# Performance work log

Measured on AMD Instinct MI355X. Metric: run time of the kernel, lower is better.

Reference implementation:

```python
import jax, jax.numpy as jnp
from jax import lax
import numpy as np

D_MODEL = 2048
BATCH = 4
SEQ = 8192
DEPTH = 1

MIX_WIDTH = D_MODEL
NSA_HEAD_DIM = 64
NSA_HEADS = (MIX_WIDTH // 2) // NSA_HEAD_DIM
NSA_KV_HEADS = max(1, NSA_HEADS // 4)
NSA_GROUP = NSA_HEADS // NSA_KV_HEADS
NSA_WIDTH = NSA_HEADS * NSA_HEAD_DIM
NSA_KV_WIDTH = NSA_KV_HEADS * NSA_HEAD_DIM
CMP_LEN = 32
CMP_STRIDE = 16
CMP_HIDDEN = 128
SLC_BLOCK = 64
SLC_TOPK = 16
SLC_LOCAL = 2
WINDOW = 512
NSA_QBLOCK = 64
SLC_FORCE_SCORE = 1e4
NEG_INF = -1e30
RET_HEADS = 8
RET_WIDTH = MIX_WIDTH - NSA_WIDTH
RET_V_DIM = RET_WIDTH // RET_HEADS
RET_QK_DIM = RET_V_DIM
RET_CHUNK = 128
IN_SIZES = (NSA_WIDTH,) + (NSA_KV_WIDTH,) * 6 + (3 * NSA_HEADS, RET_HEADS * RET_QK_DIM, RET_HEADS * RET_QK_DIM, RET_WIDTH, RET_WIDTH)
IN_WIDTH = NSA_WIDTH + 6 * NSA_KV_WIDTH + 3 * NSA_HEADS + 2 * RET_HEADS * RET_QK_DIM + 2 * RET_WIDTH
PEER_HEADS = 8
PEER_N_KEYS = 128
PEER_EXPERTS = PEER_N_KEYS * PEER_N_KEYS
PEER_TOPK = 16
PEER_QUERY_DIM = 256
PEER_CHUNK = 128
EPS = 1e-6


F32 = jnp.float32


def rmsnorm(x, g):
    xf = x.astype(F32)
    y = xf * lax.rsqrt(jnp.mean(xf * xf, axis=-1, keepdims=True) + EPS)
    return (y * g.astype(F32)).astype(x.dtype)


def alibi_slopes(n):
    return jnp.exp2(-8.0 * (jnp.arange(n, dtype=F32) + 1.0) / n)


def split_cols(a, sizes):
    idx = []
    acc = 0
    for s in sizes[:-1]:
        acc += s
        idx.append(acc)
    return jnp.split(a, idx, axis=-1)


def nsa_compress(k, pe, w1, w2, idx):
    B, n_cmp, L = k.shape[0], idx.shape[0], idx.shape[1]
    blk = k[:, idx] + pe[:, None, :]
    blk = jnp.swapaxes(blk, 2, 3).reshape(B, n_cmp, NSA_KV_HEADS, L * NSA_HEAD_DIM)
    out = jax.nn.gelu(blk @ w1) @ w2
    return jnp.swapaxes(out, 1, 2)


def nsa_attention(q, kc, vc, ks, vs, kw, vw, gates, pe_k, pe_v, ck_w1, ck_w2, cv_w1, cv_w2):
    B, S = q.shape[0], q.shape[1]
    G, R, dk, QB = NSA_KV_HEADS, NSA_GROUP, NSA_HEAD_DIM, NSA_QBLOCK
    scale = dk ** -0.5
    dt = q.dtype
    n_cmp = (S - CMP_LEN) // CMP_STRIDE + 1
    cmp_idx = np.arange(n_cmp)[:, None] * CMP_STRIDE + np.arange(CMP_LEN)[None, :]
    cmp_end = jnp.asarray(cmp_idx[:, -1], jnp.int32)
    Kc = nsa_compress(kc, pe_k, ck_w1, ck_w2, cmp_idx)
    Vc = nsa_compress(vc, pe_v, cv_w1, cv_w2, cmp_idx)
    n_slc = S // SLC_BLOCK
    top_n = min(SLC_TOPK, n_slc)
    slc_start = np.arange(n_slc) * SLC_BLOCK
    overlap = jnp.asarray(((cmp_idx[:, :1] < slc_start[None, :] + SLC_BLOCK)
                           & (cmp_idx[:, -1:] >= slc_start[None, :])).astype(np.float32))
    Ks = ks.reshape(B, n_slc, SLC_BLOCK, G, dk).transpose(0, 3, 1, 2, 4)
    Vs = vs.reshape(B, n_slc, SLC_BLOCK, G, dk).transpose(0, 3, 1, 2, 4)
    Kw = jnp.pad(kw, ((0, 0), (WINDOW, 0), (0, 0), (0, 0)))
    Vw = jnp.pad(vw, ((0, 0), (WINDOW, 0), (0, 0), (0, 0)))
    slopes = alibi_slopes(NSA_HEADS).reshape(G, R)[:, :, None, None]
    nqb = S // QB
    qb = q.reshape(B, nqb, QB, G, R, dk).transpose(1, 0, 3, 4, 2, 5)
    gb = gates.reshape(B, nqb, QB, G, R, 3).transpose(1, 0, 3, 4, 2, 5)
    b_ix = jnp.arange(B)[:, None, None, None]
    g_ix = jnp.arange(G)[None, :, None, None]
    blk_ids = jnp.arange(n_slc)
    in_blk = jnp.arange(SLC_BLOCK)
    win_off = jnp.arange(WINDOW + QB)

    def query_block(args):
        i, qi, gi = args
        t = i * QB + jnp.arange(QB)
        d_c = t[:, None] - cmp_end[None, :]
        valid_c = d_c >= 0
        s_c = jnp.einsum('bgrqd,bgnd->bgrqn', qi, Kc).astype(F32) * scale - slopes * d_c.astype(F32)
        p_c = jnp.where(valid_c, jax.nn.softmax(jnp.where(valid_c, s_c, NEG_INF), axis=-1), 0.0)
        o_c = jnp.einsum('bgrqn,bgnd->bgrqd', p_c.astype(dt), Vc)
        imp = jnp.einsum('bgrqn,nm->bgqm', p_c, overlap)
        back = (t // SLC_BLOCK)[:, None] - blk_ids[None, :]
        valid_s = back >= 0
        forced = valid_s & ((blk_ids[None, :] == 0) | (back < SLC_LOCAL))
        imp = jnp.where(forced, SLC_FORCE_SCORE, jnp.where(valid_s, imp, -1.0))
        _, sel = lax.top_k(imp, top_n)
        K_sel = Ks[b_ix, g_ix, sel].reshape(B, G, QB, top_n * SLC_BLOCK, dk)
        V_sel = Vs[b_ix, g_ix, sel].reshape(B, G, QB, top_n * SLC_BLOCK, dk)
        pos_s = (sel[..., None] * SLC_BLOCK + in_blk).reshape(B, G, QB, top_n * SLC_BLOCK)
        d_s = (t[None, None, :, None] - pos_s)[:, :, None]
        s_s = jnp.einsum('bgrqd,bgqkd->bgrqk', qi, K_sel).astype(F32) * scale - slopes * d_s.astype(F32)
        p_s = jax.nn.softmax(jnp.where(d_s >= 0, s_s, NEG_INF), axis=-1)
        o_s = jnp.einsum('bgrqk,bgqkd->bgrqd', p_s.astype(dt), V_sel)
        K_w = lax.dynamic_slice_in_dim(Kw, i * QB, WINDOW + QB, axis=1)
        V_w = lax.dynamic_slice_in_dim(Vw, i * QB, WINDOW + QB, axis=1)
        pos_w = i * QB - WINDOW + win_off
        d_w = t[:, None] - pos_w[None, :]
        valid_w = (d_w >= 0) & (d_w < WINDOW) & (pos_w[None, :] >= 0)
        s_w = jnp.einsum('bgrqd,bkgd->bgrqk', qi, K_w).astype(F32) * scale - slopes * d_w.astype(F32)
        p_w = jax.nn.softmax(jnp.where(valid_w, s_w, NEG_INF), axis=-1)
        o_w = jnp.einsum('bgrqk,bkgd->bgrqd', p_w.astype(dt), V_w)
        gw = jax.nn.sigmoid(gi.astype(F32))
        o = gw[..., 0:1] * o_c + gw[..., 1:2] * o_s + gw[..., 2:3] * o_w
        return o.astype(dt)

    out = lax.map(query_block, (jnp.arange(nqb), qb, gb))
    return out.transpose(1, 0, 4, 2, 3, 5).reshape(B, S, NSA_HEADS, dk)


def retention(q, k, v, gate, g_out):
    B, S = q.shape[0], q.shape[1]
    H, dk, dv, C = RET_HEADS, RET_QK_DIM, RET_V_DIM, RET_CHUNK
    nC = S // C
    dt = q.dtype
    lg = jnp.log1p(-jnp.exp2(-5.0 - jnp.arange(H, dtype=F32)))
    pos = jnp.arange(C, dtype=F32)
    diff = pos[:, None] - pos[None, :]
    intra_decay = jnp.where(diff >= 0, jnp.exp(lg[:, None, None] * jnp.maximum(diff, 0.0)), 0.0)
    k_decay = jnp.exp(lg[:, None] * (C - 1.0 - pos))
    q_decay = jnp.exp(lg[:, None] * (pos + 1.0))
    chunk_decay = jnp.exp(lg * C)

    def to_chunks(a):
        return a.reshape(B, nC, C, H, a.shape[-1]).transpose(0, 3, 1, 2, 4).astype(F32)

    qc = to_chunks(q)
    kc = to_chunks(k) * (dk ** -0.5)
    vc = to_chunks(v)
    att = jnp.einsum('bhncd,bhnsd->bhncs', qc, kc) * intra_decay[:, None]
    o_intra = jnp.einsum('bhncs,bhnse->bhnce', att, vc)
    kv = jnp.einsum('bhncd,bhnce->nbhde', kc * k_decay[:, None, :, None], vc)

    def step(state, kv_n):
        return state * chunk_decay[None, :, None, None] + kv_n, state

    _, r_prev = lax.scan(step, jnp.zeros((B, H, dk, dv), F32), kv)
    o_cross = jnp.einsum('bhncd,nbhde->bhnce', qc * q_decay[:, None, :, None], r_prev)
    o = (o_intra + o_cross).transpose(0, 2, 3, 1, 4).reshape(B, S, H, dv)
    mu = jnp.mean(o, axis=-1, keepdims=True)
    var = jnp.mean(jnp.square(o - mu), axis=-1, keepdims=True)
    y = (o - mu) * lax.rsqrt(var + EPS) * g_out.astype(F32)
    return (jax.nn.silu(gate.astype(F32)) * y.reshape(B, S, H * dv)).astype(dt)


def peer_ffn(h, w_q, sub_keys, w_u, w_v):
    B, S, D = h.shape
    T = B * S
    K = PEER_TOPK
    dt = h.dtype
    hf = h.reshape(T, D)
    q = (hf @ w_q).reshape(T, PEER_HEADS, 2, PEER_QUERY_DIM // 2)
    s_half = jnp.einsum('thpd,hpkd->thpk', q, sub_keys).astype(F32)
    v_half, i_half = lax.top_k(s_half, K)
    cand_s = (v_half[:, :, 0, :, None] + v_half[:, :, 1, None, :]).reshape(T, PEER_HEADS, K * K)
    cand_i = (i_half[:, :, 0, :, None] * PEER_N_KEYS + i_half[:, :, 1, None, :]).reshape(T, PEER_HEADS, K * K)
    top_s, pick = lax.top_k(cand_s, K)
    experts = jnp.take_along_axis(cand_i, pick, axis=-1)
    gates = jax.nn.softmax(top_s, axis=-1)
    n_chunks = T // PEER_CHUNK
    E = PEER_HEADS * K

    def chunk(args):
        hc, ec, gc = args
        a = jnp.einsum('cd,ced->ce', hc, w_u[ec]).astype(F32)
        coef = (gc * jax.nn.gelu(a)).astype(dt)
        return jnp.einsum('ce,ced->cd', coef, w_v[ec])

    out = lax.map(chunk, (hf.reshape(n_chunks, PEER_CHUNK, D),
                          experts.reshape(n_chunks, PEER_CHUNK, E),
                          gates.reshape(n_chunks, PEER_CHUNK, E)))
    return out.reshape(B, S, D).astype(dt)


def setup_inputs(seed: int = 0) -> dict:
    key = jax.random.key(seed)
    ks = jax.random.split(key, 24)
    L = DEPTH

    def nrm(k, shape, s):
        return jax.random.normal(k, shape, F32) * s

    return {
        "x": nrm(ks[0], (BATCH, SEQ, D_MODEL), 1.0),
        "c": nrm(ks[1], (BATCH, D_MODEL), 1.0),
        "w_ada": nrm(ks[2], (L, D_MODEL, 6 * D_MODEL), 0.5 * D_MODEL ** -0.5),
        "b_ada": nrm(ks[3], (L, 6 * D_MODEL), 0.01),
        "g_norm_mix": 1.0 + nrm(ks[4], (L, D_MODEL), 0.02),
        "g_norm_ffn": 1.0 + nrm(ks[5], (L, D_MODEL), 0.02),
        "g_norm_final": 1.0 + nrm(ks[6], (D_MODEL,), 0.02),
        "w_in": nrm(ks[7], (L, D_MODEL, IN_WIDTH), D_MODEL ** -0.5),
        "cmp_pe_k": nrm(ks[8], (L, CMP_LEN, NSA_HEAD_DIM), 0.1),
        "cmp_pe_v": nrm(ks[9], (L, CMP_LEN, NSA_HEAD_DIM), 0.1),
        "cmp_k_w1": nrm(ks[10], (L, CMP_LEN * NSA_HEAD_DIM, CMP_HIDDEN), (CMP_LEN * NSA_HEAD_DIM) ** -0.5),
        "cmp_k_w2": nrm(ks[11], (L, CMP_HIDDEN, NSA_HEAD_DIM), CMP_HIDDEN ** -0.5),
        "cmp_v_w1": nrm(ks[12], (L, CMP_LEN * NSA_HEAD_DIM, CMP_HIDDEN), (CMP_LEN * NSA_HEAD_DIM) ** -0.5),
# ... rest of the reference not shown
```

## Files before the change

### kernel.hip

```cpp
#include <hip/hip_runtime.h>
#include <hip/hip_cooperative_groups.h>
#include <stdint.h>
#include <cstdio>
#include <cstring>
namespace cg = cooperative_groups;

#define DEV __device__ __forceinline__
typedef unsigned short bf16_t;
typedef short bf16x8 __attribute__((ext_vector_type(8)));
typedef float f32x4 __attribute__((ext_vector_type(4)));
typedef unsigned u32x4 __attribute__((ext_vector_type(4)));
typedef unsigned u32x2 __attribute__((ext_vector_type(2)));

constexpr int D = 2048, NB = 4, S = 8192, T = NB * S;
constexpr int LDY = 6784;
constexpr int LDT = T + 192;
constexpr int C_QA = 0, C_KC = 1024, C_VC = 1280, C_KS = 1536, C_VS = 1792, C_KW = 2048, C_VW = 2304,
              C_QR = 2560, C_KR = 3584, C_VR = 4608, C_GR = 5632, C_GA = 6656;
constexpr int R_VS = 0, R_VW = 256, R_KR = 512, R_VR = 1536, NYT = 2560;
constexpr int LDS_BYTES = 73728;
constexpr float LOG2E = 1.4426950408889634f;

struct Params {
  const float *x, *c, *w_ada, *b_ada, *g_mix, *g_ffn, *g_final, *w_in, *pe_k, *pe_v, *ck_w1, *ck_w2, *cv_w1, *cv_w2,
// ... 42 lines not shown
  bool ok = true;
  if (mode == 1) {
    if (n < 2560) sc = n;
    else if (n < 6656) sc = n + 48;
    else if (n < 6704) sc = n - 6656 + 2560;
    else { sc = 0; ok = false; }
  }
#pragma unroll
  for (int i = 0; i < 16; ++i) {
    const int kk = ty + 4 * i;
    tile[kk * 65 + tx] = ok ? src[(size_t)(k0 + kk) * ld_src + sc] : 0.f;
  }
  __syncthreads();
  const int nn = tid >> 2, kc = (tid & 3) * 16;
  unsigned w[8];
#pragma unroll
  for (int j = 0; j < 8; ++j) w[j] = pk_bf16(tile[(kc + 2 * j) * 65 + nn], tile[(kc + 2 * j + 1) * 65 + nn]);
  u32x4* d = (u32x4*)(dst + (size_t)(n0 + nn) * Kdim + k0 + kc);
  d[0] = (u32x4){w[0], w[1], w[2], w[3]};
  d[1] = (u32x4){w[4], w[5], w[6], w[7]};
  __syncthreads();
}

DEV void convert_unit(const float* __restrict__ src, bf16_t* __restrict__ dst, int unit) {
  const int tid = threadIdx.x;
#pragma unroll
  for (int i = 0; i < 4; ++i) {
    const size_t e = (size_t)unit * 8192 + i * 2048 + tid * 8;
    const f32x4 a = *(const f32x4*)(src + e), b = *(const f32x4*)(src + e + 4);
    *(u32x4*)(dst + e) = (u32x4){pk_bf16(a[0], a[1]), pk_bf16(a[2], a[3]), pk_bf16(b[0], b[1]), pk_bf16(b[2], b[3])};
  }
}

typedef float f32x2v __attribute__((ext_vector_type(2)));
DEV unsigned pk4_fp8(float a, float b, float c, float d) {
  int w = __builtin_amdgcn_cvt_pk_fp8_f32(a, b, 0, false);
  w = __builtin_amdgcn_cvt_pk_fp8_f32(c, d, w, true);
  return (unsigned)w;
}
DEV void convert_unit_fp8(const float* __restrict__ src, unsigned char* __restrict__ dst, int unit, float scale) {
  const int tid = threadIdx.x;
#pragma unroll
  for (int i = 0; i < 2; ++i) {
    const size_t e = (size_t)unit * 8192 + i * 4096 + tid * 16;
    f32x4 a[4];
#pragma unroll
    for (int j = 0; j < 4; ++j) a[j] = *(const f32x4*)(src + e + 4 * j) * scale;
    *(u32x4*)(dst + e) = (u32x4){pk4_fp8(a[0][0], a[0][1], a[0][2], a[0][3]), pk4_fp8(a[1][0], a[1][1], a[1][2], a[1][3]),
                                 pk4_fp8(a[2][0], a[2][1], a[2][2], a[2][3]), pk4_fp8(a[3][0], a[3][1], a[3][2], a[3][3])};
  }
}
constexpr float U8_SCALE = 64.0f, V8_SCALE = 4.0f;

DEV void phase0(const Params& p, char* lds) {
  float* fl = (float*)lds;
  const int tid = threadIdx.x;
  constexpr int U_MOD = 768, U_WIN = 106 * 32, U_W1 = 128, U_W2 = 4, U_CB = 32;
  constexpr int TOT = U_MOD + U_WIN + U_W1 + U_W2 + U_CB;
  for (int u0 = blockIdx.x; u0 < TOT; u0 += gridDim.x) {
    int u = u0;
    if (u < U_MOD) {
      const int colblk = u % 48, ks = u / 48;
      for (int i = tid; i < 512; i += 256) {
        const int b = i >> 7, k = i & 127;
        const float cv = p.c[b * D + ks * 128 + k];
        fl[i] = cv * sigmoidf_(cv);
      }
      __syncthreads();
      const int col = colblk * 256 + tid;
      float a0 = 0, a1 = 0, a2 = 0, a3 = 0;
      const float* wp = p.w_ada + (size_t)(ks * 128) * 12288 + col;
#pragma unroll 8
      for (int k = 0; k < 128; ++k) {
        const float w = wp[(size_t)k * 12288];
        a0 += fl[k] * w; a1 += fl[128 + k] * w; a2 += fl[256 + k] * w; a3 += fl[384 + k] * w;
      }
      float* mp = p.mod_part + (size_t)ks * 4 * 12288 + col;
      mp[0] = a0; mp[12288] = a1; mp[2 * 12288] = a2; mp[3 * 12288] = a3;
      __syncthreads();
      continue;
    }
    u -= U_MOD;
    if (u < U_WIN) { transpose_tile(p.w_in, 6704, 1, p.WinT, 2048, (u >> 5) * 64, (u & 31) * 64, fl); continue; }
    u -= U_WIN;
    if (u < U_W1) {
      const int kv = u >> 6, r = u & 63;
      transpose_tile(kv ? p.cv_w1 : p.ck_w1, 128, 0, p.w1T + (size_t)kv * 128 * 2048, 2048, (r >> 5) * 64, (r & 31) * 64, fl);
      continue;
    }
    u -= U_W1;
    if (u < U_W2) {
      const int kv = u >> 1, r = u & 1;
      transpose_tile(kv ? p.cv_w2 : p.ck_w2, 64, 0, p.w2T + (size_t)kv * 64 * 128, 128, 0, r * 64, fl);
      continue;
    }
    u -= U_W2;
    if (u < U_CB) {
      const int kv = u >> 4, ks = u & 15, j = tid & 127, half = tid >> 7;
      const float* pe = kv ? p.pe_v : p.pe_k;
      const float* w1 = kv ? p.cv_w1 : p.ck_w1;
      const int i0 = ks * 128 + half * 64;
      float a = 0.f;
#pragma unroll 8
      for (int i = 0; i < 64; ++i) a += pe[i0 + i] * w1[(size_t)(i0 + i) * 128 + j];
      p.cbias[(kv * 32 + ks * 2 + half) * 128 + j] = a;
      continue;
    }
  }
}

DEV void phase1(const Params& p) {
  const int tid = threadIdx.x;
  for (int u = blockIdx.x; u < 192; u += gridDim.x) {
    const int idx = u * 256 + tid;
    const int col = idx % 12288;
    float a = p.b_ada[col];
#pragma unroll
    for (int ks = 0; ks < 16; ++ks) a += p.mod_part[(size_t)ks * 4 * 12288 + idx];
    p.mod[idx] = a;
  }
}

DEV void rms_mod_phase(const float* __restrict__ xin, const float* __restrict__ g, const float* __restrict__ mod, int shift_idx,
                       int scale_idx, bf16_t* __restrict__ dst) {
  const int lane = threadIdx.x & 63, wid = threadIdx.x >> 6;
  for (int u = blockIdx.x; u < T / 4; u += gridDim.x) {
    const int tok = u * 4 + wid, b = tok / S;
    const float* xr = xin + (size_t)tok * D;
    f32x4 v[8];
    float ss = 0.f;
#pragma unroll
    for (int i = 0; i < 8; ++i) {
      v[i] = *(const f32x4*)(xr + i * 256 + lane * 4);
      ss += v[i][0] * v[i][0] + v[i][1] * v[i][1] + v[i][2] * v[i][2] + v[i][3] * v[i][3];
    }
    ss = wave_sum(ss);
    const float rstd = rsqrtf(ss * (1.0f / D) + 1e-6f);
    const float* sh = mod + (size_t)b * 12288 + shift_idx * D;
    const float* sc = mod + (size_t)b * 12288 + scale_idx * D;
#pragma unroll
    for (int i = 0; i < 8; ++i) {
      const int col = i * 256 + lane * 4;
      const f32x4 gg = *(const f32x4*)(g + col), s1 = *(const f32x4*)(sc + col), s0 = *(const f32x4*)(sh + col);
      float y[4];
#pragma unroll
      for (int j = 0; j < 4; ++j) y[j] = v[i][j] * rstd * gg[j] * (1.0f + s1[j]) + s0[j];
      *(u32x2*)(dst + (size_t)tok * D + col) = (u32x2){pk_bf16(y[0], y[1]), pk_bf16(y[2], y[3])};
    }
  }
}

constexpr int GL = 72;
template <class Epi>
DEV void gemm_phase(const bf16_t* __restrict__ A, const bf16_t* __restrict__ Bt, int M, int N, int K, char* lds, const Epi& epi) {
  bf16_t* sbuf = (bf16_t*)lds;
  const int ntn = N / 128, ntm = M / 128, nk = K / 64;
  const int xcd = blockIdx.x & 7, jb = blockIdx.x >> 3, bpx = (gridDim.x + 7 - xcd) >> 3;
  const int nsgn = (ntn + 7) >> 3, nsuper = (ntm >> 3) * nsgn;
  for (int sidx = xcd; sidx < nsuper; sidx += 8)
  for (int jj = jb; jj < 64; jj += bpx) {
    const int tm = (sidx / nsgn) * 8 + (jj >> 3), tn = (sidx % nsgn) * 8 + (jj & 7);
    if (tn >= ntn) continue;
    const int tid = opaque_tid(), lane = tid & 63, wid = tid >> 6, wm = wid >> 1, wn = wid & 1, lr = lane & 15, quad = lane >> 4;
    const int srow = tid >> 3, skc = (tid & 7) * 8;
    const bf16_t* Ag = A + (size_t)(tm * 128 + srow) * K + skc;
    const bf16_t* Bg = Bt + (size_t)(tn * 128 + srow) * K + skc;
    f32x4 acc[4][4];
#pragma unroll
    for (int i = 0; i < 4; ++i)
#pragma unroll
      for (int j = 0; j < 4; ++j) acc[i][j] = (f32x4){0.f, 0.f, 0.f, 0.f};
    u32x4 xa[4], xb[4], ya[4], yb[4];
#define G_LOAD(ra, rb, kt) do { _Pragma("unroll") for (int i = 0; i < 4; ++i) { \
      ra[i] = *(const u32x4*)(Ag + (size_t)(32 * i) * K + (kt) * 64); rb[i] = *(const u32x4*)(Bg + (size_t)(32 * i) * K + (kt) * 64); } } while (0)
#define G_STORE(ra, rb, buf) do { bf16_t* nA_ = sbuf + (buf) * (256 * GL); _Pragma("unroll") for (int i = 0; i < 4; ++i) { \
      *(u32x4*)(nA_ + (srow + 32 * i) * GL + skc) = ra[i]; *(u32x4*)(nA_ + 128 * GL + (srow + 32 * i) * GL + skc) = rb[i]; } } while (0)
#define G_COMPUTE(buf) do { const bf16_t* cA = sbuf + (buf) * (256 * GL); const bf16_t* cB = cA + 128 * GL; \
      _Pragma("unroll") for (int ks = 0; ks < 2; ++ks) { bf16x8 af[4], bfr[4]; \
        _Pragma("unroll") for (int i = 0; i < 4; ++i) { af[i] = ld8(cA + (wm * 64 + i * 16 + lr) * GL + ks * 32 + quad * 8); \
                                                      bfr[i] = ld8(cB + (wn * 64 + i * 16 + lr) * GL + ks * 32 + quad * 8); } \
        _Pragma("unroll") for (int i = 0; i < 4; ++i) _Pragma("unroll") for (int j = 0; j < 4; ++j) acc[i][j] = mfma16(af[i], bfr[j], acc[i][j]); \
        __builtin_amdgcn_sched_barrier(0); } } while (0)
    G_LOAD(xa, xb, 0);
    G_STORE(xa, xb, 0);
    G_LOAD(xa, xb, 1);
    G_LOAD(ya, yb, 2);
    __syncthreads();
    for (int kt = 0; kt < nk; kt += 2) {
      G_COMPUTE(0);
      G_STORE(xa, xb, 1);
      if (kt + 3 < nk) G_LOAD(xa, xb, kt + 3);
      __syncthreads();
      G_COMPUTE(1);
      if (kt + 2 < nk) G_STORE(ya, yb, 0);
      if (kt + 4 < nk) G_LOAD(ya, yb, kt + 4);
      __syncthreads();
    }
#undef G_LOAD
#undef G_STORE
#undef G_COMPUTE
    float* sC = (float*)lds;
    if (epi.rowmajor(tn)) {
#pragma unroll
      for (int i = 0; i < 4; ++i)
#pragma unroll
        for (int j = 0; j < 4; ++j)
#pragma unroll
          for (int r = 0; r < 4; ++r) sC[(wm * 64 + i * 16 + quad * 4 + r) * 132 + wn * 64 + j * 16 + lr] = acc[i][j][r];
      __syncthreads();
      epi(tm, tn, sC);
      __syncthreads();
    }
    if (epi.transposed(tn)) {
#pragma unroll
      for (int i = 0; i < 4; ++i)
#pragma unroll
        for (int j = 0; j < 4; ++j) *(f32x4*)(sC + (wn * 64 + j * 16 + lr) * 132 + wm * 64 + i * 16 + quad * 4) = acc[i][j];
      __syncthreads();
      epi.store_t(tm, tn, sC);
      __syncthreads();
    }
  }
}

struct Epi1 {
  bf16_t* Y; bf16_t* YT;
  DEV bool rowmajor(int tn) const { return !((tn == 14 || tn == 15) || (tn == 18 || tn == 19) || (tn >= 36 && tn < 44)); }
  DEV bool transposed(int tn) const { return (tn == 14 || tn == 15) || (tn == 18 || tn == 19) || (tn >= 28 && tn < 44); }
  DEV void operator()(int tm, int tn, const float* sC) const {
    const int tid = threadIdx.x;
#pragma unroll
    for (int i = 0; i < 8; ++i) {
      const int idx = tid + 256 * i, row = idx >> 4, c8 = idx & 15;
      const f32x4 a = *(const f32x4*)(sC + row * 132 + c8 * 8), b = *(const f32x4*)(sC + row * 132 + c8 * 8 + 4);
      *(u32x4*)(Y + (size_t)(tm * 128 + row) * LDY + tn * 128 + c8 * 8) =
          (u32x4){pk_bf16(a[0], a[1]), pk_bf16(a[2], a[3]), pk_bf16(b[0], b[1]), pk_bf16(b[2], b[3])};
    }
  }
  DEV void store_t(int tm, int tn, const float* sCT) const {
    const int tid = threadIdx.x;
    int r0;
    if (tn == 14 || tn == 15) r0 = R_VS + (tn - 14) * 128;
    else if (tn == 18 || tn == 19) r0 = R_VW + (tn - 18) * 128;
    else if (tn < 36) r0 = R_KR + (tn - 28) * 128;
    else r0 = R_VR + (tn - 36) * 128;
#pragma unroll
    for (int i = 0; i < 8; ++i) {
      const int idx = tid + 256 * i, col = idx >> 4, ch = idx & 15;
      const f32x4 a = *(const f32x4*)(sCT + col * 132 + ch * 8), b = *(const f32x4*)(sCT + col * 132 + ch * 8 + 4);
      *(u32x4*)(YT + (size_t)(r0 + col) * LDT + tm * 128 + ch * 8) =
          (u32x4){pk_bf16(a[0], a[1]), pk_bf16(a[2], a[3]), pk_bf16(b[0], b[1]), pk_bf16(b[2], b[3])};
    }
  }
};
struct Epi2 {
  const float* x; const float* mod; float* X1;
  DEV bool rowmajor(int) const { return true; }
  DEV bool transposed(int) const { return false; }
  DEV void store_t(int, int, const float*) const {}
  DEV void operator()(int tm, int tn, const float* sC) const {
    const int tid = threadIdx.x, b = (tm * 128) / S;
#pragma unroll
    for (int i = 0; i < 16; ++i) {
      const int idx = tid + 256 * i, row = idx >> 5, c4 = idx & 31;
      const f32x4 v = *(const f32x4*)(sC + row * 132 + c4 * 4);
      const size_t t = (size_t)tm * 128 + row;
      const int col = tn * 128 + c4 * 4;
      const f32x4 xi = *(const f32x4*)(x + t * D + col), gt = *(const f32x4*)(mod + (size_t)b * 12288 + 2 * D + col);
      *(f32x4*)(X1 + t * D + col) = xi + gt * v;
    }
  }
};
struct Epi3 {
  bf16_t* Q;
  DEV bool rowmajor(int) const { return true; }
  DEV bool transposed(int) const { return false; }
  DEV void store_t(int, int, const float*) const {}
  DEV void operator()(int tm, int tn, const float* sC) const {
    const int tid = threadIdx.x;
#pragma unroll
    for (int i = 0; i < 8; ++i) {
      const int idx = tid + 256 * i, row = idx >> 4, c8 = idx & 15;
      const f32x4 a = *(const f32x4*)(sC + row * 132 + c8 * 8), b = *(const f32x4*)(sC + row * 132 + c8 * 8 + 4);
      *(u32x4*)(Q + (size_t)(tm * 128 + row) * D + tn * 128 + c8 * 8) =
          (u32x4){pk_bf16(a[0], a[1]), pk_bf16(a[2], a[3]), pk_bf16(b[0], b[1]), pk_bf16(b[2], b[3])};
    }
  }
};

DEV float ret_lg2(int h) { return log1pf(-ex2(-5.0f - (float)h)) * LOG2E; }

DEV void ret_state_unit(const Params& p, int u) {
  const int tid_ = opaque_tid(), lane = tid_ & 63, w = tid_ >> 6, lr = lane & 15, quad = lane >> 4;
  const int es = u & 7, h = (u >> 3) & 7, b = u >> 6;
  const float lg2 = ret_lg2(h);
  const float cd = ex2(lg2 * 128.0f);
  const float kscale = 0.08838834764831845f;
  f32x4 st[2];
  st[0] = (f32x4){0.f, 0.f, 0.f, 0.f}; st[1] = st[0];
  const bf16_t* vrow = p.YT + (size_t)(R_VR + h * 128 + es * 16 + lr) * LDT + (size_t)b * S + quad * 8;
  const bf16_t* krow0 = p.YT + (size_t)(R_KR + h * 128 + w * 32 + lr) * LDT + (size_t)b * S + quad * 8;
  const bf16_t* krow1 = krow0 + (size_t)16 * LDT;
  bf16_t* rt = p.RT + ((size_t)((b * 8 + h) * 64)) * 16384 + (size_t)(es * 16 + quad * 4) * 128 + w * 32 + lr;
  for (int n = 0; n < 64; ++n) {
#pragma unroll
    for (int nt = 0; nt < 2; ++nt)
#pragma unroll
      for (int r = 0; r < 4; ++r) {
        const float v = st[nt][r];
        rt[(size_t)n * 16384 + r * 128 + nt * 16] = (bf16_t)(pk_bf16(v, v) & 0xffffu);
      }
    if (n == 63) break;
    f32x4 kv[2];
    kv[0] = (f32x4){0.f, 0.f, 0.f, 0.f}; kv[1] = kv[0];
#pragma unroll
    for (int ks = 0; ks < 4; ++ks) {
      const u32x4 vv = *(const u32x4*)(vrow + n * 128 + ks * 32);
      const bf16x8 k0 = ld8(krow0 + n * 128 + ks * 32), k1 = ld8(krow1 + n * 128 + ks * 32);
      u32x4 vs;
#pragma unroll
      for (int q2 = 0; q2 < 4; ++q2) {
        const int j = ks * 32 + quad * 8 + q2 * 2;
        const float d0 = kscale * ex2(lg2 * (float)(127 - j)), d1 = kscale * ex2(lg2 * (float)(126 - j));
        vs[q2] = pk_bf16(bf_lo(vv[q2]) * d0, bf_hi(vv[q2]) * d1);
      }
      const bf16x8 va = as_bf8(vs);
      kv[0] = mfma16(va, k0, kv[0]);
      kv[1] = mfma16(va, k1, kv[1]);
    }
    st[0] = st[0] * cd + kv[0];
    st[1] = st[1] * cd + kv[1];
  }
}

DEV void compress_unit(const Params& p, int cu, char* lds) {
  const int tid_ = opaque_tid(), lane = tid_ & 63, w = tid_ >> 6, lr = lane & 15, quad = lane >> 4;
  const int kv = cu >> 7, rem = cu & 127, b = rem >> 5, g = (rem >> 3) & 3, nb = rem & 7;
  const int srccol = (kv ? C_VC : C_KC) + g * 64;
  const bf16_t* w1T = p.w1T + (size_t)kv * 128 * 2048;
  const bf16_t* w2T = p.w2T + (size_t)kv * 64 * 128;
  const float* cb = p.cbias + kv * 32 * 128;
  bf16_t* h1 = (bf16_t*)lds;
  f32x4 acc[4][2];
#pragma unroll
  for (int m = 0; m < 4; ++m) { acc[m][0] = (f32x4){0.f, 0.f, 0.f, 0.f}; acc[m][1] = acc[m][0]; }
  const bf16_t* b0 = w1T + (size_t)(w * 32 + lr) * 2048 + quad * 8;
  const bf16_t* b1 = b0 + (size_t)16 * 2048;
  const bf16_t* ybase = p.Y + (size_t)b * S * LDY + srccol;
#pragma unroll 2
  for (int ks = 0; ks < 64; ++ks) {
    const int l = ks >> 1, dof = (ks & 1) * 32 + quad * 8;
    const bf16x8 bf0 = ld8(b0 + ks * 32), bf1 = ld8(b1 + ks * 32);
#pragma unroll
    for (int m = 0; m < 4; ++m) {
      int tok = 16 * (nb * 64 + m * 16 + lr) + l;
      tok = tok < S ? tok : S - 1;
      const bf16x8 af = ld8(ybase + (size_t)tok * LDY + dof);
      acc[m][0] = mfma16(af, bf0, acc[m][0]);
      acc[m][1] = mfma16(af, bf1, acc[m][1]);
    }
  }
#pragma unroll
  for (int nt = 0; nt < 2; ++nt) {
    const int hc = w * 32 + nt * 16 + lr;
    float bias = 0.f;
#pragma unroll
    for (int pp = 0; pp < 32; ++pp) bias += cb[pp * 128 + hc];
#pragma unroll
    for (int m = 0; m < 4; ++m)
#pragma unroll
      for (int r = 0; r < 4; ++r) {
        const float v = gelu_tanh(acc[m][nt][r] + bias);
        h1[(m * 16 + quad * 4 + r) * 136 + hc] = (bf16_t)(pk_bf16(v, v) & 0xffffu);
      }
// ... 672 lines not shown
    __syncthreads();
    for (int tt = 0; tt < 4; ++tt) {
      const int tok = w * 4 + tt;
      int a = -1, bq = 0;
      {
        int c = lane;
        if (c < 16) { a = 0; bq = c; }
        else if (c < 24) { a = 1; bq = c - 16; }
        else if (c < 29) { a = 2; bq = c - 24; }
        else if (c < 33) { a = 3; bq = c - 29; }
        else if (c < 36) { a = 4; bq = c - 33; }
        else if (c < 38) { a = 5; bq = c - 36; }
        else if (c < 40) { a = 6; bq = c - 38; }
        else if (c < 42) { a = 7; bq = c - 40; }
        else if (c < 50) { a = c - 34; bq = 0; }
      }
      const bool act = a >= 0;
      const int ka = tk[(0 * 16 + tok) * 16 + (act ? a : 0)], kb = tk[(1 * 16 + tok) * 16 + bq];
      const float myv = act ? key_val(ka) + key_val(kb) : -3.0e38f;
      float* cv = cval + tok * 64;
      cv[lane] = myv;
      int rank = 0;
      for (int j = 0; j < 50; ++j) {
        const float vj = cv[j];
        rank += (vj > myv) || (vj == myv && j < lane);
      }
      float mx = act && rank == 0 ? myv : -3.0e38f;
#pragma unroll
      for (int o = 32; o >= 1; o >>= 1) mx = fmaxf(mx, __shfl_xor(mx, o));
      const bool win = act && rank < 16;
      const float ev = win ? __expf(myv - mx) : 0.f;
      const float sum = wave_sum(ev);
      if (win) {
        const int i0 = 127 - (ka & 0x7f), i1 = 127 - (kb & 0x7f);
        exi[tok * 128 + h * 16 + rank] = i0 * 128 + i1;
        exg[tok * 128 + h * 16 + rank] = ev / sum;
      }
    }
    __syncthreads();
  }
  for (int tt = 0; tt < 4; ++tt) {
    const int tok = w * 4 + tt;
    const size_t gt = (size_t)t0 + tok;
    const int b = (int)(gt / S);
    float hf[32];
#pragma unroll
    for (int i = 0; i < 2; ++i)
#pragma unroll
      for (int hh = 0; hh < 2; ++hh) {
        const u32x4 hv = *(const u32x4*)(p.H2 + gt * D + (i * 64 + lane) * 16 + hh * 8);
#pragma unroll
        for (int j = 0; j < 4; ++j) { hf[i * 16 + hh * 8 + 2 * j] = bf_lo(hv[j]); hf[i * 16 + hh * 8 + 2 * j + 1] = bf_hi(hv[j]); }
      }
    auto load_rows = [&](u32x4 (&r)[8], const unsigned char* base, int e0) {
#pragma unroll
      for (int k = 0; k < 4; ++k) {
        const unsigned char* rp = base + (size_t)exi[tok * 128 + e0 + k] * D + lane * 16;
        r[2 * k] = *(const u32x4*)rp; r[2 * k + 1] = *(const u32x4*)(rp + 1024);
      }
    };
    auto dot_rows = [&](const u32x4 (&r)[8], int e0) {
      float sv[4];
#pragma unroll
      for (int k = 0; k < 4; ++k) {
        float sa = 0.f, sb = 0.f;
#pragma unroll
        for (int j = 0; j < 4; ++j) {
          const f32x2v a0 = __builtin_amdgcn_cvt_pk_f32_fp8((int)r[2 * k][j], false), a1 = __builtin_amdgcn_cvt_pk_f32_fp8((int)r[2 * k][j], true);
          const f32x2v b0 = __builtin_amdgcn_cvt_pk_f32_fp8((int)r[2 * k + 1][j], false), b1 = __builtin_amdgcn_cvt_pk_f32_fp8((int)r[2 * k + 1][j], true);
          sa += a0[0] * hf[j * 4 + 0] + a0[1] * hf[j * 4 + 1] + a1[0] * hf[j * 4 + 2] + a1[1] * hf[j * 4 + 3];
          sb += b0[0] * hf[16 + j * 4 + 0] + b0[1] * hf[16 + j * 4 + 1] + b1[0] * hf[16 + j * 4 + 2] + b1[1] * hf[16 + j * 4 + 3];
        }
        sv[k] = sa + sb;
      }
      float r2[2], r1;
      const bool h32 = (lane & 32) != 0, h16 = (lane & 16) != 0;
#pragma unroll
      for (int k = 0; k < 2; ++k) { const float mine = h32 ? sv[k + 2] : sv[k], oth = h32 ? sv[k] : sv[k + 2]; r2[k] = mine + __shfl_xor(oth, 32); }
      { const float mine = h16 ? r2[1] : r2[0], oth = h16 ? r2[0] : r2[1]; r1 = mine + __shfl_xor(oth, 16); }
      r1 += __shfl_xor(r1, 8); r1 += __shfl_xor(r1, 4); r1 += __shfl_xor(r1, 2); r1 += __shfl_xor(r1, 1);
      if ((lane & 15) == 0) {
        const int k = (h32 ? 2 : 0) + (h16 ? 1 : 0);
        const int ei = tok * 128 + e0 + k;
        exg[ei] = exg[ei] * gelu_tanh(r1 * (1.0f / U8_SCALE)) * (1.0f / V8_SCALE);
      }
    };
    u32x4 ra[8], rb[8];
    load_rows(ra, p.U8, 0);
#pragma unroll 1
    for (int e0 = 0; e0 < 128; e0 += 8) {
      load_rows(rb, p.U8, e0 + 4);
      dot_rows(ra, e0);
      load_rows(ra, p.U8, e0 + 8 < 128 ? e0 + 8 : 124);
      dot_rows(rb, e0 + 4);
    }
    float oacc[32];
#pragma unroll
    for (int i = 0; i < 32; ++i) oacc[i] = 0.f;
    auto acc_rows = [&](const u32x4 (&r)[8], int e0) {
#pragma unroll
      for (int k = 0; k < 4; ++k) {
        const float coef = exg[tok * 128 + e0 + k];
#pragma unroll
        for (int j = 0; j < 4; ++j) {
          const f32x2v a0 = __builtin_amdgcn_cvt_pk_f32_fp8((int)r[2 * k][j], false), a1 = __builtin_amdgcn_cvt_pk_f32_fp8((int)r[2 * k][j], true);
          const f32x2v b0 = __builtin_amdgcn_cvt_pk_f32_fp8((int)r[2 * k + 1][j], false), b1 = __builtin_amdgcn_cvt_pk_f32_fp8((int)r[2 * k + 1][j], true);
          oacc[j * 4 + 0] += coef * a0[0]; oacc[j * 4 + 1] += coef * a0[1]; oacc[j * 4 + 2] += coef * a1[0]; oacc[j * 4 + 3] += coef * a1[1];
          oacc[16 + j * 4 + 0] += coef * b0[0]; oacc[16 + j * 4 + 1] += coef * b0[1]; oacc[16 + j * 4 + 2] += coef * b1[0]; oacc[16 + j * 4 + 3] += coef * b1[1];
        }
      }
    };
    load_rows(ra, p.V8, 0);
#pragma unroll 1
    for (int e0 = 0; e0 < 128; e0 += 8) {
      load_rows(rb, p.V8, e0 + 4);
      acc_rows(ra, e0);
      load_rows(ra, p.V8, e0 + 8 < 128 ? e0 + 8 : 124);
      acc_rows(rb, e0 + 4);
    }
    const float* g2 = p.mod + (size_t)b * 12288 + 5 * D;
    float ss = 0.f;
#pragma unroll
    for (int i = 0; i < 2; ++i)
#pragma unroll
      for (int q4 = 0; q4 < 4; ++q4) {
        const int col = (i * 64 + lane) * 16 + q4 * 4;
        const f32x4 x1 = *(const f32x4*)(p.X1 + gt * D + col), gg = *(const f32x4*)(g2 + col);
#pragma unroll
        for (int j = 0; j < 4; ++j) {
          const float v = x1[j] + gg[j] * oacc[i * 16 + q4 * 4 + j];
          oacc[i * 16 + q4 * 4 + j] = v;
          ss += v * v;
        }
      }
    ss = wave_sum(ss);
    const float rstd = rsqrtf(ss * (1.0f / D) + 1e-6f);
#pragma unroll
    for (int i = 0; i < 2; ++i)
#pragma unroll
      for (int q4 = 0; q4 < 4; ++q4) {
        const int col = (i * 64 + lane) * 16 + q4 * 4;
        const f32x4 gf = *(const f32x4*)(p.g_final + col);
        f32x4 o;
#pragma unroll
        for (int j = 0; j < 4; ++j) o[j] = oacc[i * 16 + q4 * 4 + j] * rstd * gf[j];
        *(f32x4*)(p.out + gt * D + col) = o;
      }
  }
  __syncthreads();
}

DEV void phase9(const Params& p, char* lds) {
  for (int u = blockIdx.x; u < T / 16; u += gridDim.x) peer_unit(p, u, lds);
}

DEV void gbar(unsigned* bar, unsigned& gen) {
  asm volatile("s_waitcnt vmcnt(0) lgkmcnt(0)" ::: "memory");
  __syncthreads();
  gen += 1u;
  if (threadIdx.x == 0) {
    __builtin_amdgcn_fence(__ATOMIC_RELEASE, "agent");
    asm volatile("s_waitcnt vmcnt(0)" ::: "memory");
    const unsigned G = gridDim.x, bidx = blockIdx.x;
    if ((G & 63u) == 0u) {
      const unsigned x = bidx & 7u, j = bidx >> 3, n2 = G >> 6;
      unsigned* c1 = bar + 64 * (x * 8 + (j >> 3));
      unsigned* c2 = bar + 64 * (64 + x);
      unsigned* c3 = bar + 64 * 72;
      unsigned* flag = bar + 64 * (73 + x);
      if (__hip_atomic_fetch_add(c1, 1u, __ATOMIC_RELAXED, __HIP_MEMORY_SCOPE_AGENT) + 1u == gen * 8u)
        if (__hip_atomic_fetch_add(c2, 1u, __ATOMIC_RELAXED, __HIP_MEMORY_SCOPE_AGENT) + 1u == gen * n2)
          if (__hip_atomic_fetch_add(c3, 1u, __ATOMIC_RELAXED, __HIP_MEMORY_SCOPE_AGENT) + 1u == gen * 8u)
            for (unsigned k = 0; k < 8u; ++k) __hip_atomic_store(bar + 64 * (73 + k), gen, __ATOMIC_RELAXED, __HIP_MEMORY_SCOPE_AGENT);
      while (__hip_atomic_load(flag, __ATOMIC_RELAXED, __HIP_MEMORY_SCOPE_AGENT) < gen) __builtin_amdgcn_s_sleep(2);
    } else {
      unsigned* c = bar + 64 * 72;
      __hip_atomic_fetch_add(c, 1u, __ATOMIC_RELAXED, __HIP_MEMORY_SCOPE_AGENT);
      while (__hip_atomic_load(c, __ATOMIC_RELAXED, __HIP_MEMORY_SCOPE_AGENT) < gen * G) __builtin_amdgcn_s_sleep(2);
    }
    __builtin_amdgcn_fence(__ATOMIC_ACQUIRE, "agent");
    asm volatile("s_waitcnt vmcnt(0)" ::: "memory");
  }
  __syncthreads();
}

__global__ void __launch_bounds__(256, 2) mega(Params p_unused) {
  __shared__ __attribute__((aligned(16))) char lds[LDS_BYTES];
  cg::grid_group grid = cg::this_grid();
  const Params& p = *(const Params*)__builtin_amdgcn_kernarg_segment_ptr();
  const int lo = p.ph_lo, hi = p.ph_hi;
  unsigned gen = 0u;
  if (hi > lo) grid.sync();
#ifndef ONLY
#define ONLY -1
#endif
#ifndef REP
#define REP -1
#endif
#define PH_ON(n) ((ONLY < 0 || ONLY == (n)) && lo <= (n) && (n) <= hi)
#define RP(n) for (int rep_ = 0; rep_ < ((REP == (n)) ? 2 : 1); ++rep_)
#define SYNC_AFTER(n) if (lo <= (n) && (n) < hi) gbar(p.bar, gen);
  if (PH_ON(0)) RP(0) phase0(p, lds);
  SYNC_AFTER(0)
  if (PH_ON(1)) phase1(p);
  SYNC_AFTER(1)
  if (PH_ON(2)) RP(2) rms_mod_phase(p.x, p.g_mix, p.mod, 0, 1, p.H);
  SYNC_AFTER(2)
  if (PH_ON(3)) RP(3) { Epi1 e{p.Y, p.YT}; gemm_phase(p.H, p.WinT, T, LDY, D, lds, e); conv_drain(p, lds); }
  SYNC_AFTER(3)
  if (PH_ON(4)) RP(4) phase4(p, lds);
  SYNC_AFTER(4)
  if (PH_ON(5)) RP(5) phase5(p, lds);
  SYNC_AFTER(5)
  if (PH_ON(6)) RP(6) { Epi2 e{p.x, p.mod, p.X1}; gemm_phase(p.Omix, p.WoutT, T, D, D, lds, e); }
  SYNC_AFTER(6)
  if (PH_ON(7)) RP(7) rms_mod_phase(p.X1, p.g_ffn, p.mod, 3, 4, p.H2);
  SYNC_AFTER(7)
  if (PH_ON(8)) RP(8) { Epi3 e{p.Qp}; gemm_phase(p.H2, p.WqT, T, D, D, lds, e); }
  SYNC_AFTER(8)
  if (PH_ON(9)) RP(9) phase9(p, lds);
}

extern "C" void kernel_launch(void* const* d_in, const int* in_sizes, int n_in, void* d_out, int out_size, void* d_ws, size_t ws_size,
                              hipStream_t stream) {
  static int grid_blocks = 0;
  if (!grid_blocks) {
    int dev = 0, cus = 0, per_cu = 0;
    (void)hipGetDevice(&dev);
    (void)hipDeviceGetAttribute(&cus, hipDeviceAttributeMultiprocessorCount, dev);
    (void)hipOccupancyMaxActiveBlocksPerMultiprocessor(&per_cu, mega, 256, 0);
    if (per_cu < 1) per_cu = 1;
    if (per_cu > 2) per_cu = 2;
    grid_blocks = cus * per_cu;
  }
  Params p;
  memset(&p, 0, sizeof(p));
  const float* const* in = (const float* const*)d_in;
  p.x = in[0]; p.c = in[1]; p.w_ada = in[2]; p.b_ada = in[3]; p.g_mix = in[4]; p.g_ffn = in[5]; p.g_final = in[6]; p.w_in = in[7];
  p.pe_k = in[8]; p.pe_v = in[9]; p.ck_w1 = in[10]; p.ck_w2 = in[11]; p.cv_w1 = in[12]; p.cv_w2 = in[13]; p.g_nsa = in[14];
  p.g_ret = in[15]; p.w_out = in[16]; p.w_q = in[17]; p.sub_keys = in[18]; p.peer_u = in[19]; p.peer_v = in[20];
  p.out = (float*)d_out;
  char* ws = (char*)d_ws;
  size_t off = 0;
  auto take = [&](size_t bytes) { char* r = ws + off; off += (bytes + 255) & ~(size_t)255; return r; };
  p.bar = (unsigned*)take(32768);
  p.mod_part = (float*)take((size_t)16 * 4 * 12288 * 4);
  p.mod = (float*)take((size_t)4 * 12288 * 4);
  p.cbias = (float*)take((size_t)2 * 32 * 128 * 4);
  p.WinT = (bf16_t*)take((size_t)LDY * 2048 * 2);
  p.WoutT = (bf16_t*)take((size_t)2048 * 2048 * 2);
  p.WqT = (bf16_t*)take((size_t)2048 * 2048 * 2);
  p.SK = (bf16_t*)take((size_t)8 * 2 * 128 * 128 * 2);
  p.U8 = (unsigned char*)take((size_t)16384 * 2048);
  p.V8 = (unsigned char*)take((size_t)16384 * 2048);
  p.w1T = (bf16_t*)take((size_t)2 * 128 * 2048 * 2);
  p.w2T = (bf16_t*)take((size_t)2 * 64 * 128 * 2);
  p.Kc = (bf16_t*)take((size_t)16 * 512 * 64 * 2);
  p.VcT = (bf16_t*)take((size_t)16 * 64 * 512 * 2);
  p.RT = (bf16_t*)take((size_t)32 * 64 * 16384 * 2);
  p.H = (bf16_t*)take((size_t)T * D * 2);
  p.Omix = p.H;
  p.Y = (bf16_t*)take((size_t)T * LDY * 2);
  p.X1 = (float*)p.Y;
  p.H2 = (bf16_t*)((char*)p.Y + (size_t)T * D * 4);
  p.YT = (bf16_t*)take((size_t)NYT * LDT * 2);
  p.Qp = p.YT;
  if (off > ws_size) fprintf(stderr, "workspace too small: need %zu have %zu\n", off, ws_size);
  p.ph_lo = 0; p.ph_hi = 9;
  (void)hipMemsetAsync(p.bar, 0, 32768, stream);
  void* args[] = {&p};
  hipError_t e = hipLaunchCooperativeKernel((void*)mega, dim3(grid_blocks), dim3(256), args, 0, stream);
  if (e != hipSuccess) fprintf(stderr, "cooperative launch failed: %s (grid %d)\n", hipGetErrorString(e), grid_blocks);
}
```

Measured before the change: 6.333 ms.

## Overlap PEER query GEMM with PEER phase via per-row-panel counters

Removes the grid barrier between the PEER query projection GEMM and the PEER retrieval phase. A subset of blocks computes GEMM tiles in row-major panel order and bumps a per-row-panel completion counter. Every block then pulls PEER units from an atomic work queue and spins until the panel it needs is complete. This lets PEER work start while the GEMM tail is still running and balances load dynamically, at the cost of atomic traffic, spin-waiting and a GEMM tile order that drops the XCD-aware swizzle for L2 locality.

```diff
diff --git a/kernel.hip b/kernel.hip
--- a/kernel.hip
+++ b/kernel.hip
@@ -218,15 +218,23 @@
 
 constexpr int GL = 72;
 template <class Epi>
-DEV void gemm_phase(const bf16_t* __restrict__ A, const bf16_t* __restrict__ Bt, int M, int N, int K, char* lds, const Epi& epi) {
+DEV void gemm_phase(const bf16_t* __restrict__ A, const bf16_t* __restrict__ Bt, int M, int N, int K, char* lds, const Epi& epi,
+                    int panel_blocks = 0, unsigned* panel_cnt = nullptr) {
   bf16_t* sbuf = (bf16_t*)lds;
   const int ntn = N / 128, ntm = M / 128, nk = K / 64;
   const int xcd = blockIdx.x & 7, jb = blockIdx.x >> 3, bpx = (gridDim.x + 7 - xcd) >> 3;
   const int nsgn = (ntn + 7) >> 3, nsuper = (ntm >> 3) * nsgn;
-  for (int sidx = xcd; sidx < nsuper; sidx += 8)
-  for (int jj = jb; jj < 64; jj += bpx) {
-    const int tm = (sidx / nsgn) * 8 + (jj >> 3), tn = (sidx % nsgn) * 8 + (jj & 7);
-    if (tn >= ntn) continue;
+  const int niter = panel_blocks > 0 ? ((int)blockIdx.x < panel_blocks ? (ntm * ntn - (int)blockIdx.x + panel_blocks - 1) / panel_blocks : 0)
+                                     : ((nsuper - xcd + 7) >> 3) * (jb < 64 ? (64 - jb + bpx - 1) / bpx : 0);
+  const int npb = jb < 64 ? (64 - jb + bpx - 1) / bpx : 0;
+  for (int it = 0; it < niter; ++it) {
+    int tm, tn;
+    if (panel_blocks > 0) { const int i = (int)blockIdx.x + it * panel_blocks; tm = i / ntn; tn = i - tm * ntn; }
+    else {
+      const int sidx = xcd + 8 * (it / npb), jj = jb + bpx * (it % npb);
+      tm = (sidx / nsgn) * 8 + (jj >> 3); tn = (sidx % nsgn) * 8 + (jj & 7);
+      if (tn >= ntn) continue;
+    }
     const int tid = opaque_tid(), lane = tid & 63, wid = tid >> 6, wm = wid >> 1, wn = wid & 1, lr = lane & 15, quad = lane >> 4;
     const int srow = tid >> 3, skc = (tid & 7) * 8;
     const bf16_t* Ag = A + (size_t)(tm * 128 + srow) * K + skc;
@@ -286,6 +294,15 @@
       epi.store_t(tm, tn, sC);
       __syncthreads();
     }
+    if (panel_blocks > 0) {
+      asm volatile("s_waitcnt vmcnt(0)" ::: "memory");
+      __syncthreads();
+      if (threadIdx.x == 0) {
+        __builtin_amdgcn_fence(__ATOMIC_RELEASE, "agent");
+        asm volatile("s_waitcnt vmcnt(0)" ::: "memory");
+        __hip_atomic_fetch_add(panel_cnt + 16 * tm, 1u, __ATOMIC_RELAXED, __HIP_MEMORY_SCOPE_AGENT);
+      }
+    }
   }
 }
 
@@ -1264,6 +1281,25 @@
 
 DEV void phase9(const Params& p, char* lds) {
   for (int u = blockIdx.x; u < T / 16; u += gridDim.x) peer_unit(p, u, lds);
+}
+DEV void phase9_dynamic(const Params& p, char* lds, unsigned* unit_cnt, unsigned* panel_cnt) {
+  int* slot = (int*)(lds + LDS_BYTES - 16);
+  for (;;) {
+    __syncthreads();
+    if (threadIdx.x == 0) {
+      const int u = (int)__hip_atomic_fetch_add(unit_cnt, 1u, __ATOMIC_RELAXED, __HIP_MEMORY_SCOPE_AGENT);
+      if (u < T / 16) {
+        while (__hip_atomic_load(panel_cnt + 16 * (u >> 3), __ATOMIC_RELAXED, __HIP_MEMORY_SCOPE_AGENT) < 16u) __builtin_amdgcn_s_sleep(8);
+        __builtin_amdgcn_fence(__ATOMIC_ACQUIRE, "agent");
+        asm volatile("s_waitcnt vmcnt(0)" ::: "memory");
+      }
+      *slot = u;
+    }
+    __syncthreads();
+    const int u = *slot;
+    if (u >= T / 16) break;
+    peer_unit(p, u, lds);
+  }
 }
 
 DEV void gbar(unsigned* bar, unsigned& gen) {
@@ -1328,9 +1364,12 @@
   SYNC_AFTER(6)
   if (PH_ON(7)) RP(7) rms_mod_phase(p.X1, p.g_ffn, p.mod, 3, 4, p.H2);
   SYNC_AFTER(7)
-  if (PH_ON(8)) RP(8) { Epi3 e{p.Qp}; gemm_phase(p.H2, p.WqT, T, D, D, lds, e); }
-  SYNC_AFTER(8)
-  if (PH_ON(9)) RP(9) phase9(p, lds);
+  if (PH_ON(8)) {
+    Epi3 e{p.Qp};
+    unsigned* panel_cnt = p.bar + 8192;
+    gemm_phase(p.H2, p.WqT, T, D, D, lds, e, (int)gridDim.x >= 256 ? 128 : (int)gridDim.x, panel_cnt);
+    phase9_dynamic(p, lds, p.bar + 64 * 101, panel_cnt);
+  }
 }
 
 extern "C" void kernel_launch(void* const* d_in, const int* in_sizes, int n_in, void* d_out, int out_size, void* d_ws, size_t ws_size,
@@ -1355,7 +1394,7 @@
   char* ws = (char*)d_ws;
   size_t off = 0;
   auto take = [&](size_t bytes) { char* r = ws + off; off += (bytes + 255) & ~(size_t)255; return r; };
-  p.bar = (unsigned*)take(32768);
+  p.bar = (unsigned*)take(65536);
   p.mod_part = (float*)take((size_t)16 * 4 * 12288 * 4);
   p.mod = (float*)take((size_t)4 * 12288 * 4);
   p.cbias = (float*)take((size_t)2 * 32 * 128 * 4);
@@ -1379,7 +1418,7 @@
   p.Qp = p.YT;
   if (off > ws_size) fprintf(stderr, "workspace too small: need %zu have %zu\n", off, ws_size);
   p.ph_lo = 0; p.ph_hi = 9;
-  (void)hipMemsetAsync(p.bar, 0, 32768, stream);
+  (void)hipMemsetAsync(p.bar, 0, 65536, stream);
   void* args[] = {&p};
   hipError_t e = hipLaunchCooperativeKernel((void*)mega, dim3(grid_blocks), dim3(256), args, 0, stream);
   if (e != hipSuccess) fprintf(stderr, "cooperative launch failed: %s (grid %d)\n", hipGetErrorString(e), grid_blocks);
```

Result: no change. 6.277 ms (-0.9%).
